# Optimization experiments

Measured on AMD Instinct MI355X. Metric: run time of the kernel, lower is better.

## Reference

```python
import numpy as np
import jax, jax.numpy as jnp
from jax import lax

D_MODEL = 1024
BATCH = 2
SEQ = 8192
DEPTH = 2

HEAD_DIM = 64
ROPE_THETA = 10000.0
RMS_EPS = 1e-6
Q_BLOCK = 128
NEG_INF = -1e30
FORCE = 1e30

POOL_WINDOWS = (2, 4, 8, 16)
POOL_GROUPS = len(POOL_WINDOWS)
POOL_GROUP_DIM = D_MODEL // 16
POOL_DIM = POOL_GROUPS * POOL_GROUP_DIM
POOL_MAXW = max(POOL_WINDOWS)

NSA_HEADS = D_MODEL // 128
NSA_KV_GROUPS = 2
NSA_HPG = NSA_HEADS // NSA_KV_GROUPS
NSA_DIM = NSA_HEADS * HEAD_DIM
NSA_KV_DIM = NSA_KV_GROUPS * HEAD_DIM
CMP_BLOCK = 32
CMP_STRIDE = 16
CMP_HIDDEN = 256
SEL_BLOCK = 64
SEL_COUNT = 16
WINDOW = 512

MOBA_HEADS = 4
MOBA_DIM = MOBA_HEADS * HEAD_DIM
MOBA_BLOCK = 256
MOBA_TOPK = 3

D_FF = ((8 * D_MODEL + 3 * 256 - 1) // (3 * 256)) * 256

IN_SIZES = (POOL_DIM, NSA_DIM, 6 * NSA_KV_DIM, 3 * NSA_HEADS, 3 * MOBA_DIM, 3 * D_MODEL)
IN_COLS = sum(IN_SIZES)


def rms_norm(x, g):
    xf = x.astype(jnp.float32)
    y = xf * lax.rsqrt(jnp.mean(xf * xf, axis=-1, keepdims=True) + RMS_EPS)
    return (y * g.astype(jnp.float32)).astype(x.dtype)


def rope_tables(seq):
    pos = jnp.arange(seq, dtype=jnp.float32)
    inv_freq = ROPE_THETA ** (-jnp.arange(0, HEAD_DIM, 2, dtype=jnp.float32) / HEAD_DIM)
    ang = pos[:, None] * inv_freq[None, :]
    return jnp.cos(ang), jnp.sin(ang)


def apply_rope(x, cos, sin):
    half = HEAD_DIM // 2
    x1, x2 = x[..., :half], x[..., half:]
    c = cos[:, None, :].astype(x.dtype)
    s = sin[:, None, :].astype(x.dtype)
    return jnp.concatenate([x1 * c - x2 * s, x2 * c + x1 * s], axis=-1)


def masked_softmax(scores, mask):
    s = jnp.where(mask, scores.astype(jnp.float32), NEG_INF)
    m = jnp.max(s, axis=-1, keepdims=True)
    p = jnp.exp(s - m) * mask
    return p / jnp.maximum(jnp.sum(p, axis=-1, keepdims=True), 1e-30)


def pool_mixer(u, pool_w, pool_scale):
    B, S, C = u.shape
    uf = u.astype(jnp.float32)
    csum = jnp.concatenate([jnp.zeros((B, POOL_MAXW, C), jnp.float32), jnp.cumsum(uf, axis=1)], axis=1)
    t = jnp.arange(S)
    pooled = []
    for gi, w in enumerate(POOL_WINDOWS):
        sl = slice(gi * POOL_GROUP_DIM, (gi + 1) * POOL_GROUP_DIM)
        total = csum[:, POOL_MAXW:POOL_MAXW + S, sl] - csum[:, POOL_MAXW - w:POOL_MAXW - w + S, sl]
        count = jnp.minimum(t + 1, w).astype(jnp.float32)
        pooled.append(total / count[None, :, None])
    d = jnp.concatenate(pooled, axis=-1) - uf
    d = d.reshape(B, S, POOL_GROUPS, POOL_GROUP_DIM)
    y = jnp.einsum("bsgc,gce->bsge", d, pool_w.astype(jnp.float32)).reshape(B, S, C)
    return (y * pool_scale.astype(jnp.float32)).astype(u.dtype)


def nsa_compress(kv, pos_emb, w1, b1, w2, b2):
    B, S, G, D = kv.shape
    n_cmp = (S - CMP_BLOCK) // CMP_STRIDE + 1
    idx = jnp.arange(n_cmp)[:, None] * CMP_STRIDE + jnp.arange(CMP_BLOCK)[None, :]
    blocks = kv[:, idx] + pos_emb[:, None, :]
    flat = blocks.transpose(0, 1, 3, 2, 4).reshape(B, n_cmp, G, CMP_BLOCK * D)
    hid = jax.nn.gelu(flat @ w1 + b1)
    return hid @ w2 + b2


def nsa_mixer(q, k_cmp, v_cmp, k_sel, v_sel, k_win, v_win, gate_logits, cmp_pos, cmp_w1, cmp_b1, cmp_w2, cmp_b2):
    B, S = q.shape[0], q.shape[1]
    G, Hg, D = NSA_KV_GROUPS, NSA_HPG, HEAD_DIM
    scale = HEAD_DIM ** -0.5
    qg = q.reshape(B, S, G, Hg, D)
    kc = nsa_compress(k_cmp, cmp_pos[0], cmp_w1[0], cmp_b1[0], cmp_w2[0], cmp_b2[0])
    vc = nsa_compress(v_cmp, cmp_pos[1], cmp_w1[1], cmp_b1[1], cmp_w2[1], cmp_b2[1])
    n_cmp = kc.shape[1]
    n_sel = S // SEL_BLOCK
    n_top = min(SEL_COUNT, n_sel)
    ratio = SEL_BLOCK // CMP_STRIDE
    overlap = CMP_BLOCK // CMP_STRIDE
    agg_w = np.convolve(np.ones(ratio), np.ones(overlap))
    pad_front = overlap - 1
    pad_back = ratio * n_sel + len(agg_w) - 1 - pad_front - n_cmp
    cmp_end = jnp.arange(n_cmp) * CMP_STRIDE + CMP_BLOCK - 1
    k_sel_blk = k_sel.transpose(0, 2, 1, 3).reshape(B, G, n_sel, SEL_BLOCK, D)
    v_sel_blk = v_sel.transpose(0, 2, 1, 3).reshape(B, G, n_sel, SEL_BLOCK, D)
    k_win_pad = jnp.pad(k_win, ((0, 0), (WINDOW, 0), (0, 0), (0, 0)))
    v_win_pad = jnp.pad(v_win, ((0, 0), (WINDOW, 0), (0, 0), (0, 0)))
    b_idx = jnp.arange(B)[:, None, None, None]
    g_idx = jnp.arange(G)[None, :, None, None]
    blk = jnp.arange(n_sel)

    def chunk(c):
        q0 = c * Q_BLOCK
        tq = q0 + jnp.arange(Q_BLOCK)
        qc = lax.dynamic_slice_in_dim(qg, q0, Q_BLOCK, axis=1)
        s_cmp = jnp.einsum("bqghd,bngd->bghqn", qc, kc) * scale
        p_cmp = masked_softmax(s_cmp, cmp_end[None, :] <= tq[:, None])
        o_cmp = jnp.einsum("bghqn,bngd->bqghd", p_cmp.astype(vc.dtype), vc)
        p_grp = jnp.sum(p_cmp, axis=2)
        p_pad = jnp.pad(p_grp, ((0, 0), (0, 0), (0, 0), (pad_front, pad_back)))
        p_slc = sum(float(agg_w[w]) * p_pad[..., w:w + ratio * n_sel:ratio] for w in range(len(agg_w)))
        cur = tq // SEL_BLOCK
        started = blk[None, :] <= cur[:, None]
        forced = (blk[None, :] == 0) | (blk[None, :] == cur[:, None]) | (blk[None, :] == cur[:, None] - 1)
        s_slc = jnp.where(forced, FORCE, jnp.where(started, p_slc, NEG_INF))
        _, sel = lax.top_k(s_slc, n_top)
        kb = k_sel_blk[b_idx, g_idx, sel].reshape(B, G, Q_BLOCK, n_top * SEL_BLOCK, D)
        vb = v_sel_blk[b_idx, g_idx, sel].reshape(B, G, Q_BLOCK, n_top * SEL_BLOCK, D)
        kpos = (sel[..., None] * SEL_BLOCK + jnp.arange(SEL_BLOCK)).reshape(B, G, Q_BLOCK, n_top * SEL_BLOCK)
        m_sel = (kpos <= tq[:, None])[:, :, None]
        s_sel = jnp.einsum("bqghd,bgqnd->bghqn", qc, kb) * scale
        p_sel = masked_softmax(s_sel, m_sel)
        o_sel = jnp.einsum("bghqn,bgqnd->bqghd", p_sel.astype(vb.dtype), vb)
        kw = lax.dynamic_slice_in_dim(k_win_pad, q0, Q_BLOCK + WINDOW, axis=1)
        vw = lax.dynamic_slice_in_dim(v_win_pad, q0, Q_BLOCK + WINDOW, axis=1)
        kpos_w = q0 - WINDOW + jnp.arange(Q_BLOCK + WINDOW)
        m_win = (kpos_w[None, :] <= tq[:, None]) & (kpos_w[None, :] > tq[:, None] - WINDOW) & (kpos_w[None, :] >= 0)
        s_win = jnp.einsum("bqghd,bkgd->bghqk", qc, kw) * scale
        p_win = masked_softmax(s_win, m_win)
        o_win = jnp.einsum("bghqk,bkgd->bqghd", p_win.astype(vw.dtype), vw)
        return o_cmp, o_sel, o_win

    o_cmp, o_sel, o_win = lax.map(chunk, jnp.arange(S // Q_BLOCK))

    def unchunk(y):
        return jnp.moveaxis(y, 0, 1).reshape(B, S, NSA_HEADS, D)

    g = jax.nn.sigmoid(gate_logits)
    out = g[..., 0:1] * unchunk(o_cmp) + g[..., 1:2] * unchunk(o_sel) + g[..., 2:3] * unchunk(o_win)
    return out.reshape(B, S, NSA_DIM)


def moba_mixer(q, k, v):
    B, S, H, D = q.shape
    scale = HEAD_DIM ** -0.5
    n_blk = -(-S // MOBA_BLOCK)
    s_pad = n_blk * MOBA_BLOCK - S
    k_pad = jnp.pad(k, ((0, 0), (0, s_pad), (0, 0), (0, 0)))
    v_pad = jnp.pad(v, ((0, 0), (0, s_pad), (0, 0), (0, 0)))
    k_blk = k_pad.reshape(B, n_blk, MOBA_BLOCK, H, D).transpose(0, 3, 1, 2, 4)
    v_blk = v_pad.reshape(B, n_blk, MOBA_BLOCK, H, D).transpose(0, 3, 1, 2, 4)
    k_mean = jnp.mean(k_blk.astype(jnp.float32), axis=3).astype(k.dtype)
    n_top = max(1, min(MOBA_TOPK, n_blk - 1))
    b_idx = jnp.arange(B)[:, None, None, None]
    h_idx = jnp.arange(H)[None, :, None, None]
    blk = jnp.arange(n_blk)

    def chunk(c):
        q0 = c * Q_BLOCK
        tq = q0 + jnp.arange(Q_BLOCK)
        own = q0 // MOBA_BLOCK
        qc = lax.dynamic_slice_in_dim(q, q0, Q_BLOCK, axis=1)
        s_gate = jnp.einsum("bqhd,bhnd->bhqn", qc, k_mean).astype(jnp.float32)
        s_gate = jnp.where(blk < own, s_gate, NEG_INF)
        _, sel = lax.top_k(s_gate, n_top)
        sel_ok = sel < own
        kb = k_blk[b_idx, h_idx, sel].reshape(B, H, Q_BLOCK, n_top * MOBA_BLOCK, D)
        vb = v_blk[b_idx, h_idx, sel].reshape(B, H, Q_BLOCK, n_top * MOBA_BLOCK, D)
        s_sel = jnp.einsum("bqhd,bhqnd->bhqn", qc, kb) * scale
        m_sel = jnp.repeat(sel_ok, MOBA_BLOCK, axis=-1)
        ko = lax.dynamic_slice_in_dim(k_pad, own * MOBA_BLOCK, MOBA_BLOCK, axis=1)
        vo = lax.dynamic_slice_in_dim(v_pad, own * MOBA_BLOCK, MOBA_BLOCK, axis=1)
        s_own = jnp.einsum("bqhd,bkhd->bhqk", qc, ko) * scale
        kpos = own * MOBA_BLOCK + jnp.arange(MOBA_BLOCK)
        m_own = jnp.broadcast_to(kpos[None, :] <= tq[:, None], (B, H, Q_BLOCK, MOBA_BLOCK))
        p = masked_softmax(jnp.concatenate([s_sel, s_own], axis=-1),
                           jnp.concatenate([m_sel, m_own], axis=-1)).astype(v.dtype)
        n_s = n_top * MOBA_BLOCK
        return (jnp.einsum("bhqn,bhqnd->bqhd", p[..., :n_s], vb)
                + jnp.einsum("bhqk,bkhd->bqhd", p[..., n_s:], vo))

    out = lax.map(chunk, jnp.arange(S // Q_BLOCK))
    return jnp.moveaxis(out, 0, 1).reshape(B, S, H * D)


def setup_inputs(seed: int = 0) -> dict:
    key = jax.random.key(seed)
    ks = jax.random.split(key, 20)
    f32 = jnp.float32

    def nrm(k, shape, s):
        return jax.random.normal(k, shape, f32) * s

    return {
        "x": nrm(ks[0], (BATCH, SEQ, D_MODEL), 1.0),
        "attn_norm": 1.0 + nrm(ks[1], (DEPTH, D_MODEL), 0.05),
        "w_in": nrm(ks[2], (DEPTH, D_MODEL, IN_COLS), D_MODEL ** -0.5),
        "b_in": nrm(ks[3], (DEPTH, IN_COLS), 0.02),
        "pool_w": nrm(ks[4], (DEPTH, POOL_GROUPS, POOL_GROUP_DIM, POOL_GROUP_DIM), POOL_GROUP_DIM ** -0.5),
        "pool_scale": 1.0 + nrm(ks[5], (DEPTH, POOL_DIM), 0.05),
        "cmp_pos": nrm(ks[6], (DEPTH, 2, CMP_BLOCK, HEAD_DIM), 0.1),
        "cmp_w1": nrm(ks[7], (DEPTH, 2, CMP_BLOCK * HEAD_DIM, CMP_HIDDEN), (CMP_BLOCK * HEAD_DIM) ** -0.5),
        "cmp_b1": nrm(ks[8], (DEPTH, 2, CMP_HIDDEN), 0.02),
        "cmp_w2": nrm(ks[9], (DEPTH, 2, CMP_HIDDEN, HEAD_DIM), CMP_HIDDEN ** -0.5),
        "cmp_b2": nrm(ks[10], (DEPTH, 2, HEAD_DIM), 0.02),
        "w_br_pool": nrm(ks[11], (DEPTH, POOL_DIM, D_MODEL), POOL_DIM ** -0.5),
        "w_br_nsa": nrm(ks[12], (DEPTH, NSA_DIM, D_MODEL), NSA_DIM ** -0.5),
        "w_br_moba": nrm(ks[13], (DEPTH, MOBA_DIM, D_MODEL), MOBA_DIM ** -0.5),
        "w_out": nrm(ks[14], (DEPTH, D_MODEL, D_MODEL), D_MODEL ** -0.5),
# ... rest of the reference not shown
```

## Files before the change

kernel.hip:

```cpp
#include <hip/hip_runtime.h>
#include <hip/hip_cooperative_groups.h>
#include <cstdio>
#include <cstdint>
#include <cmath>
namespace cg = cooperative_groups;

#define LAS __attribute__((address_space(3)))
typedef unsigned short bf16_t;
typedef short bf16x8 __attribute__((ext_vector_type(8)));
typedef short s16x4 __attribute__((ext_vector_type(4)));
typedef float f32x2 __attribute__((ext_vector_type(2)));
typedef float f32x4 __attribute__((ext_vector_type(4)));
typedef float f32x16 __attribute__((ext_vector_type(16)));
typedef unsigned u32x4 __attribute__((ext_vector_type(4)));
typedef unsigned u32x2 __attribute__((ext_vector_type(2)));
typedef __bf16 bf16x2_t __attribute__((ext_vector_type(2)));

constexpr int SEQ = 8192, BATCH = 2, MTOK = BATCH * SEQ, DM = 1024, DEPTH = 2;
constexpr int IN_COLS = 5400, NIN = 5632, DFF = 2816, NGU = 5632;
constexpr float RMS_EPS = 1e-6f;
constexpr float QSCALE = 0.125f * 1.4426950408889634f;

__device__ __forceinline__ unsigned cvtpk(float lo, float hi) { f32x2 v = {lo, hi}; bf16x2_t b = __builtin_convertvector(v, bf16x2_t); return __builtin_bit_cast(unsigned, b); }
__device__ __forceinline__ float bflo(unsigned w) { return __uint_as_float(w << 16); }
// ... 265 lines not shown
constexpr int KCS = 1040, KSLOT = 8 * KCS, VSLOT = 8192;
constexpr int L_K0 = 0, L_K1 = KSLOT, L_V0 = 2 * KSLOT, L_V1 = 2 * KSLOT + VSLOT, L_WSF = 2 * KSLOT + 2 * VSLOT, L_PS = L_WSF + 8 * 256, L_MSK = L_PS + 64 * 128 * 4,
              L_UNI = L_MSK + 1024, L_LIST = L_UNI + 64, L_END = L_LIST + 512, L_OT = L_END + 64, L_TOTAL = L_OT + 8 * 8192;
#define LBAR() asm volatile("s_waitcnt lgkmcnt(0)\n\ts_barrier" ::: "memory")
#define LWAIT() asm volatile("s_waitcnt lgkmcnt(0)" ::: "memory")
__device__ __forceinline__ int crow(int r, int hi) { return (r & 3) + 8 * (r >> 2) + 4 * hi; }
__device__ __forceinline__ float swap_other(float v, int hi) { auto rr = __builtin_amdgcn_permlane32_swap(__float_as_uint(v), __float_as_uint(v), false, false); return __uint_as_float(hi ? rr[0] : rr[1]); }
__device__ __forceinline__ void qkt(f32x16& p0, f32x16& p1, const LAS char* Ks, const bf16x8* qr, int r32, int hi) {
    const LAS char* kb = Ks + hi * KCS + r32 * 16;
    p0 = f32x16{}; p1 = f32x16{};
#pragma unroll
    for (int d0 = 0; d0 < 4; ++d0) {
        const bf16x8 b0 = *(const LAS bf16x8*)(kb + d0 * 2 * KCS), b1 = *(const LAS bf16x8*)(kb + d0 * 2 * KCS + 512);
        p0 = __builtin_amdgcn_mfma_f32_32x32x16_bf16(b0, qr[d0], p0, 0, 0, 0); p1 = __builtin_amdgcn_mfma_f32_32x32x16_bf16(b1, qr[d0], p1, 0, 0, 0); }
}
__device__ __forceinline__ void pv(f32x16* o, int vb, bf16x8 pa0, bf16x8 pa1, bf16x8 pa2, bf16x8 pa3) {
#pragma unroll
    for (int d0 = 0; d0 < 2; ++d0) { s16x4 lo[4], hi[4];
#pragma unroll
        for (int ks = 0; ks < 4; ++ks) {
            asm volatile("ds_read_b64_tr_b16 %0,%1 offset:%c2" : "=&v"(lo[ks]) : "v"(vb), "i"(d0 * 4096 + ks * 1024) : "memory");
            asm volatile("ds_read_b64_tr_b16 %0,%1 offset:%c2" : "=&v"(hi[ks]) : "v"(vb), "i"(d0 * 4096 + ks * 1024 + 512) : "memory"); }
        asm volatile("s_waitcnt lgkmcnt(0)" ::: "memory"); __builtin_amdgcn_sched_barrier(0);
#define PK(k) (bf16x8){lo[k][0], lo[k][1], lo[k][2], lo[k][3], hi[k][0], hi[k][1], hi[k][2], hi[k][3]}
        o[d0] = __builtin_amdgcn_mfma_f32_32x32x16_bf16(pa0, PK(0), o[d0], 0, 0, 0);
        o[d0] = __builtin_amdgcn_mfma_f32_32x32x16_bf16(pa1, PK(1), o[d0], 0, 0, 0);
        o[d0] = __builtin_amdgcn_mfma_f32_32x32x16_bf16(pa2, PK(2), o[d0], 0, 0, 0);
        o[d0] = __builtin_amdgcn_mfma_f32_32x32x16_bf16(pa3, PK(3), o[d0], 0, 0, 0);
#undef PK
    }
}
__device__ __forceinline__ float rowmax(const f32x16& p0, const f32x16& p1, int hi) {
    float a = __builtin_fmaxf(p0[0], p1[0]);
#pragma unroll
    for (int r = 1; r < 16; ++r) a = __builtin_fmaxf(__builtin_fmaxf(a, p0[r]), p1[r]);
    return __builtin_fmaxf(a, swap_other(a, hi));
}
struct KVRegs { u32x4 k, v; };
__device__ __forceinline__ void tile_load(KVRegs& R, const bf16_t* K, const bf16_t* V, int tid) { R.k = *(const u32x4*)(K + tid * 8); R.v = *(const u32x4*)(V + tid * 8); }
__device__ __forceinline__ void tile_store(const KVRegs& R, LAS char* Ks, LAS char* Vs, int tid) {
    const int row = tid >> 3, c = tid & 7;
    *(LAS u32x4*)(Ks + c * KCS + row * 16) = R.k;
    *(LAS u32x4*)(Vs + (c >> 2) * 4096 + (row >> 4) * 1024 + (row & 15) * 64 + (c & 3) * 16) = R.v;
}
__device__ __forceinline__ void ps_accum(const f32x16 p, int jb, LAS float* ps_row, bool writer) {
// ... 4 lines not shown
        const int j = jb + 2 * rg;
        if (writer) { __hip_atomic_fetch_add(ps_row + j, a, __ATOMIC_RELAXED, __HIP_MEMORY_SCOPE_WORKGROUP); if (j + 1 < 128) __hip_atomic_fetch_add(ps_row + j + 1, bq, __ATOMIC_RELAXED, __HIP_MEMORY_SCOPE_WORKGROUP); }
    }
}
struct Ctx { LAS char* lds; LAS float* wsf; LAS float* otl; int tid, wid, lane, r32, hi, vbl; };
template <int MODE, class Src, class Msk>
__device__ __forceinline__ void run_branch(const Ctx& C, int nt, const Src& src, const Msk& msk, const bf16x8* qr, float& m, float& l, f32x16* o, float invl, LAS float* ps_row, bool ps_writer) {
    if (nt <= 0) return;
    KVRegs R; const bf16_t *kp, *vp;
    src(0, kp, vp); tile_load(R, kp, vp, C.tid);
    LBAR();
    for (int it = 0; it < nt; ++it) {
        LAS char* Ks = C.lds + ((it & 1) ? L_K1 : L_K0); LAS char* Vs = C.lds + ((it & 1) ? L_V1 : L_V0);
        tile_store(R, Ks, Vs, C.tid);
        if (it + 1 < nt) { src(it + 1, kp, vp); tile_load(R, kp, vp, C.tid); }
        LBAR();
        int klo, khi; const bool nm = msk(it, klo, khi);
        const bool kill = khi < klo;
        if (!__any(!kill)) continue;
        f32x16 p0, p1; qkt(p0, p1, Ks, qr, C.r32, C.hi);
        if (__any(nm && !kill)) {
#pragma unroll
            for (int r = 0; r < 16; ++r) { const int kv = crow(r, C.hi); if (kv < klo || kv > khi) p0[r] = -INFINITY; if (kv + 32 < klo || kv + 32 > khi) p1[r] = -INFINITY; }
        }
        if constexpr (MODE == 2) {
            const float sub = kill ? INFINITY : m;
#pragma unroll
            for (int r = 0; r < 16; ++r) { p0[r] = __builtin_amdgcn_exp2f(p0[r] - sub) * invl; p1[r] = __builtin_amdgcn_exp2f(p1[r] - sub) * invl; }
            ps_accum(p0, 16 * it + C.hi, ps_row, ps_writer); ps_accum(p1, 16 * it + 8 + C.hi, ps_row, ps_writer);
        } else {
            float rm = rowmax(p0, p1, C.hi); if (kill) rm = -INFINITY;
            const bool grow = rm > m + 8.0f;
            if (__any(grow)) {
                const float mn = grow ? rm : m, alpha = __builtin_amdgcn_exp2f(m - mn);
                l *= alpha; m = mn;
// ... 2 lines not shown
                    LWAIT();
#pragma unroll
                    for (int r = 0; r < 16; ++r) { const float f = C.wsf[crow(r, C.hi)]; o[0][r] *= f; o[1][r] *= f; }
                    LWAIT();
                }
            }
            const float sub = kill ? INFINITY : m;
            float s = 0.f;
#pragma unroll
            for (int r = 0; r < 16; ++r) { p0[r] = __builtin_amdgcn_exp2f(p0[r] - sub); p1[r] = __builtin_amdgcn_exp2f(p1[r] - sub); s += p0[r] + p1[r]; }
            l += s;
        }
        if constexpr (MODE != 0) {
            u32x4 w0 = {cvtpk(p0[0], p0[1]), cvtpk(p0[2], p0[3]), cvtpk(p0[4], p0[5]), cvtpk(p0[6], p0[7])}, w1 = {cvtpk(p0[8], p0[9]), cvtpk(p0[10], p0[11]), cvtpk(p0[12], p0[13]), cvtpk(p0[14], p0[15])};
            u32x4 w2 = {cvtpk(p1[0], p1[1]), cvtpk(p1[2], p1[3]), cvtpk(p1[4], p1[5]), cvtpk(p1[6], p1[7])}, w3 = {cvtpk(p1[8], p1[9]), cvtpk(p1[10], p1[11]), cvtpk(p1[12], p1[13]), cvtpk(p1[14], p1[15])};
            pv(o, (int)(unsigned)(uintptr_t)Vs + C.vbl, __builtin_bit_cast(bf16x8, w0), __builtin_bit_cast(bf16x8, w1), __builtin_bit_cast(bf16x8, w2), __builtin_bit_cast(bf16x8, w3));
        }
    }
}
template <bool FIRST> __device__ __forceinline__ void merge_branch(const Ctx& C, const f32x16* o, float factor) {
    if (C.hi == 0) C.wsf[C.r32] = factor;
    LWAIT();
#pragma unroll
    for (int r = 0; r < 16; ++r) { const float f = C.wsf[crow(r, C.hi)];
        if (FIRST) { C.otl[r * 64] = o[0][r] * f; C.otl[(16 + r) * 64] = o[1][r] * f; }
        else { C.otl[r * 64] += o[0][r] * f; C.otl[(16 + r) * 64] += o[1][r] * f; } }
    LWAIT();
}
struct Bufs { const bf16_t *Qn, *KV, *Mo, *KC, *KM, *Gn; bf16_t* Abr; };
constexpr size_t KV_STRIDE = (size_t)MTOK * 128, MO_STRIDE = (size_t)MTOK * 256;

// ... 15 lines not shown
    const bf16_t* kc = B.KC + (size_t)(0 * 4 + b * 2 + g) * 512 * 64; const bf16_t* vc = B.KC + (size_t)(1 * 4 + b * 2 + g) * 512 * 64;
    auto srcC = [&](int it, const bf16_t*& kp, const bf16_t*& vp) { kp = kc + (size_t)it * 4096; vp = vc + (size_t)it * 4096; };
    auto mskC = [&](int it, int& klo, int& khi) { klo = 0; khi = nv - 1 - 64 * it; return khi < 63; };
    float m = -1e30f, l = 0.f;
    run_branch<0>(C, ntc, srcC, mskC, qr, m, l, o, 0.f, nullptr, false);
    l += swap_other(l, hi);
    const float invl = l > 0.f ? 1.0f / l : 0.f;
    for (int e = C.tid; e < 64 * 128; e += 512) Ps[e] = 0.f;
    if (C.tid < 8) Uni[C.tid] = 0u;
    o[0] = f32x16{}; o[1] = f32x16{};
    run_branch<2>(C, ntc, srcC, mskC, qr, m, l, o, invl, Ps + qi * 128, hh == 0);
    merge_branch<true>(C, o, g0);
    LBAR();
    {
        const int nf = cur == 0 ? 1 : (cur == 1 ? 2 : 3), kp_ = 16 - nf, lane = C.lane;
        for (int qq = 0; qq < 8; ++qq) {
            const int q = 8 * wid + qq; LAS float* ps = Ps + q * 128;
            const int j0 = lane, j1 = lane + 64;
            const bool f0 = (j0 == 0 || j0 == cur || j0 == cur - 1) && j0 <= cur, f1 = (j1 == cur || j1 == cur - 1) && j1 <= cur;
            const bool va0 = j0 <= cur && !f0, va1 = j1 <= cur && !f1;
            const float v0 = va0 ? ps[j0] : -1.f, v1 = va1 ? ps[j1] : -1.f;
            int r0 = 0, r1 = 0;
            for (int e = 1; e <= cur; ++e) {
                float ve = ps[e]; if (e == cur || e == cur - 1) ve = -2.f;
                r0 += (ve > v0 || (ve == v0 && e < j0)) ? 1 : 0; r1 += (ve > v1 || (ve == v1 && e < j1)) ? 1 : 0;
            }
            const bool s0 = f0 || (va0 && r0 < kp_), s1 = f1 || (va1 && r1 < kp_);
            const unsigned long long b0 = __ballot(s0), b1 = __ballot(s1);
            if (lane == 0) { Mk[q * 4 + 0] = (unsigned)b0; Mk[q * 4 + 1] = (unsigned)(b0 >> 32); Mk[q * 4 + 2] = (unsigned)b1; Mk[q * 4 + 3] = (unsigned)(b1 >> 32);
                __hip_atomic_fetch_or(&Uni[0], (unsigned)b0, __ATOMIC_RELAXED, __HIP_MEMORY_SCOPE_WORKGROUP); __hip_atomic_fetch_or(&Uni[1], (unsigned)(b0 >> 32), __ATOMIC_RELAXED, __HIP_MEMORY_SCOPE_WORKGROUP); __hip_atomic_fetch_or(&Uni[2], (unsigned)b1, __ATOMIC_RELAXED, __HIP_MEMORY_SCOPE_WORKGROUP); __hip_atomic_fetch_or(&Uni[3], (unsigned)(b1 >> 32), __ATOMIC_RELAXED, __HIP_MEMORY_SCOPE_WORKGROUP); }
        }
    }
// ... 131 lines not shown
            const unsigned tg = og / nx;
            if (og + 1u == (tg + 1u) * nx) xb_add(&bar[XB_TOPGEN], 1u);
            else XB_SPIN(xb_ld(&bar[XB_TOPGEN]) == tg, bar);
            __builtin_amdgcn_fence(__ATOMIC_ACQUIRE, "agent");
            xb_add(&bar[XB_XGEN(b.x)], 1u);
            asm volatile("s_waitcnt vmcnt(0)" ::: "memory");
        } else {
            XB_SPIN(xb_ld(&bar[XB_XGEN(b.x)]) == gen, bar);
            __builtin_amdgcn_fence(__ATOMIC_ACQUIRE, "agent");
            asm volatile("s_waitcnt vmcnt(0)" ::: "memory");
        }
    }
    __syncthreads();
}

constexpr size_t MiB = 1u << 20;
constexpr size_t WS_CTL = 0, WS_ORDER = 4096, WS_BAR = 8192;
constexpr size_t WS_W = 1 * MiB, OFF_WIN = 0, OFF_WGU = 11 * MiB, OFF_WD = 22 * MiB, OFF_WBR = 28 * MiB, OFF_WOUT = 30 * MiB, OFF_W1 = 32 * MiB, OFF_W2 = 34 * MiB,
                 OFF_BIN = 34 * MiB + 65536, OFF_CB1 = OFF_BIN + 32768  , OFF_CB2 = OFF_CB1 + 65536;
constexpr size_t WS_TAB = 36 * MiB, WS_SSP = 38 * MiB, WS_KC = 39 * MiB, WS_KM = 39 * MiB + 512 * 1024, WS_GN = 40 * MiB, WS_XB = 42 * MiB, WS_BIG = 74 * MiB,
                 WS_U = 170 * MiB, WS_QN = 178 * MiB, WS_KV = 194 * MiB, WS_MO = 218 * MiB, WS_MRG = 178 * MiB, WS_END = 242 * MiB;
constexpr int LDS_BYTES = 147456;

__device__ __forceinline__ int dint(int pos) { return (pos >> 1) + 32 * (pos & 1); }
__device__ __forceinline__ int in_orig(int c) {
    if (c < 256) return c;
    if (c < 768) { const int c2 = c - 256; return 256 + (c2 >> 6) * 64 + dint(c2 & 63); }
    if (c < 1536) { const int c2 = c - 768, tt = c2 >> 8, bj = (c2 >> 7) & 1, g = (c2 >> 6) & 1, pos = c2 & 63; return 768 + (2 * tt + bj) * 128 + g * 64 + (bj == 0 ? dint(pos) : pos); }
    if (c < 2304) { const int c2 = c - 1536, part = c2 >> 8, h = (c2 >> 6) & 3, pos = c2 & 63; return 1560 + part * 256 + h * 64 + (part < 2 ? dint(pos) : pos); }
    if (c < 5376) return 2328 + (c - 2304);
// ... 18 lines not shown

__device__ __forceinline__ void phase0(ArgsP a, int l, LAS unsigned char* lds, int tid, int lane, int wave, int gw, int NGW) {
    unsigned char* ws = a->ws;
    LAS float* scr = (LAS float*)(lds + wave * 8704);
    const float* attn_norm = a->in[1] + (size_t)l * DM; const float* w_in = a->in[2] + (size_t)l * DM * IN_COLS; const float* b_in = a->in[3] + (size_t)l * IN_COLS;
    const float* pool_w = a->in[4] + (size_t)l * 4 * 64 * 64; const float* pool_scale = a->in[5] + (size_t)l * 256; const float* cmp_pos = a->in[6] + (size_t)l * 2 * 32 * 64;
    const float* cmp_w1 = a->in[7] + (size_t)l * 2 * 2048 * 256; const float* cmp_b1 = a->in[8] + (size_t)l * 2 * 256; const float* cmp_w2 = a->in[9] + (size_t)l * 2 * 256 * 64; const float* cmp_b2 = a->in[10] + (size_t)l * 2 * 64;
    const float* w_br_pool = a->in[11] + (size_t)l * 256 * DM; const float* w_br_nsa = a->in[12] + (size_t)l * 512 * DM; const float* w_br_moba = a->in[13] + (size_t)l * 256 * DM;
    const float* w_out = a->in[14] + (size_t)l * DM * DM; const float* ffn_norm = a->in[15] + (size_t)l * DM; const float* w_gate = a->in[16] + (size_t)l * DM * DFF; const float* w_up = a->in[17] + (size_t)l * DM * DFF;
    const float* w_down = a->in[18] + (size_t)l * DFF * DM;
    bf16_t* Win = (bf16_t*)(ws + WS_W + OFF_WIN); bf16_t* Wgu = (bf16_t*)(ws + WS_W + OFF_WGU); bf16_t* Wd = (bf16_t*)(ws + WS_W + OFF_WD); bf16_t* Wbr = (bf16_t*)(ws + WS_W + OFF_WBR);
    bf16_t* Wout = (bf16_t*)(ws + WS_W + OFF_WOUT); bf16_t* W1t = (bf16_t*)(ws + WS_W + OFF_W1); bf16_t* W2t = (bf16_t*)(ws + WS_W + OFF_W2);
    float* bin = (float*)(ws + WS_W + OFF_BIN); float* cb1 = (float*)(ws + WS_W + OFF_CB1); float* cb2 = (float*)(ws + WS_W + OFF_CB2);
    constexpr int I_A = 16 * 176, I_B = 16 * 176, I_C = 44 * 32, I_D = 16 * 32, I_E = 16 * 32, I_F = 2 * 32 * 8, I_G = 2 * 4 * 2;
    constexpr int NITEMS = I_A + I_B + I_C + I_D + I_E + I_F + I_G;
    for (int it = gw; it < NITEMS; it += NGW) {
        int r = it;
        if (r < I_A) { const int kb = r / 176, nb = r % 176; cvt_tile(scr, lane, 64 * kb, 32 * nb, Win, DM, [&](int k, int n) { const int o = in_orig(n); return o >= 0 ? w_in[(size_t)k * IN_COLS + o] * attn_norm[k] : 0.f; }); continue; } r -= I_A;
        if (r < I_B) { const int kb = r / 176, nb = r % 176; cvt_tile(scr, lane, 64 * kb, 32 * nb, Wgu, DM, [&](int k, int n) { const int j = (n >> 8) * 128 + (n & 127); const float* s = ((n >> 7) & 1) ? w_up : w_gate; return s[(size_t)k * DFF + j] * ffn_norm[k]; }); continue; } r -= I_B;
        if (r < I_C) { const int kb = r / 32, nb = r % 32; cvt_tile(scr, lane, 64 * kb, 32 * nb, Wd, DFF, [&](int k, int n) { return w_down[(size_t)k * DM + n]; }); continue; } r -= I_C;
        if (r < I_D) { const int kb = r / 32, nb = r % 32; cvt_tile(scr, lane, 64 * kb, 32 * nb, Wout, DM, [&](int k, int n) { return w_out[(size_t)k * DM + n]; }); continue; } r -= I_D;
        if (r < I_E) { const int kb = r / 32, nb = r % 32;
            if (kb < 4) { }
            else if (kb < 12) cvt_tile(scr, lane, 64 * kb, 32 * nb, Wbr, DM, [&](int k, int n) { return w_br_nsa[(size_t)(k - 256) * DM + n]; });
            else cvt_tile(scr, lane, 64 * kb, 32 * nb, Wbr, DM, [&](int k, int n) { return w_br_moba[(size_t)(k - 768) * DM + n]; });
            continue; } r -= I_E;
        if (r < I_F) { const int kv = r >> 8, kb = (r >> 3) & 31, nb = r & 7; const float* w1 = cmp_w1 + (size_t)kv * 2048 * 256;
            cvt_tile(scr, lane, 64 * kb, 32 * nb, W1t + (size_t)kv * 256 * 2048, 2048, [&](int k, int n) { const int pos = k & 63, d = kv == 0 ? dint(pos) : pos; return w1[(size_t)((k & ~63) + d) * 256 + n]; }); continue; } r -= I_F;
        { const int kv = r >> 3, kb = (r >> 1) & 3, nb = r & 1; const float* w2 = cmp_w2 + (size_t)kv * 256 * 64;
            cvt_tile(scr, lane, 64 * kb, 32 * nb, W2t + (size_t)kv * 64 * 256, 256, [&](int k, int n) { return w2[(size_t)k * 64 + (kv == 0 ? dint(n) : n)]; }); }
    }
    const int gt = gw * 64 + lane, NGT = NGW * 64;
    for (int c = gt; c < NIN; c += NGT) { const int o = in_orig(c); bin[c] = o >= 0 ? b_in[o] : 0.f; }
// ... 1 lines not shown
        float s = c == 0 ? cmp_b1[kv * 256 + n] : 0.f;
#pragma unroll 16
        for (int k = 0; k < 64; ++k) s += pe[k] * w1[(size_t)k * 256];
        cb1[idx] = s; }
    for (int idx = gt; idx < 256 * DM; idx += NGT) { const int k = idx >> 10, n = idx & 1023, g64 = k & ~63; float s = 0.f;
#pragma unroll 16
        for (int j = 0; j < 64; ++j) s += pool_w[k * 64 + j] * pool_scale[g64 + j] * w_br_pool[(size_t)(g64 + j) * DM + n];
        Wbr[(size_t)n * DM + k] = (bf16_t)(cvtpk(s, 0.f) & 0xffffu); }
    for (int e = gt; e < 128; e += NGT) { const int kv = e >> 6, n = e & 63; cb2[e] = cmp_b2[kv * 64 + (kv == 0 ? dint(n) : n)]; }
    if (l == 0) {
        float* tab = (float*)(ws + WS_TAB);
        for (int e = gt; e < SEQ * 32; e += NGT) { const int t = e >> 5, f = e & 31; const float inv = powf(10000.0f, -(float)(2 * f) / 64.0f); const float ang = (float)t * inv;
            const double ad = (double)ang, kq = rint(ad * 0.15915494309189535); double rr = fma(-kq, 6.283185307179586, ad); rr = fma(-kq, 2.4492935982947064e-16, rr);
            const float rf = (float)rr; tab[2 * e] = __cosf(rf); tab[2 * e + 1] = __sinf(rf); }
        const float* x = a->in[0]; bf16_t* xb = (bf16_t*)(ws + WS_XB); float* ssp = (float*)(ws + WS_SSP);
        for (int m = gw; m < MTOK; m += NGW) { const f32x4* xr = (const f32x4*)(x + (size_t)m * DM) + lane; f32x4 v[4]; float s = 0.f;
#pragma unroll
            for (int j = 0; j < 4; ++j) { v[j] = xr[64 * j]; s += (v[j][0] * v[j][0] + v[j][1] * v[j][1]) + (v[j][2] * v[j][2] + v[j][3] * v[j][3]); }
#pragma unroll
            for (int o = 1; o < 64; o <<= 1) s += __shfl_xor(s, o);
            u32x2* o8 = (u32x2*)(xb + (size_t)m * DM) + lane;
#pragma unroll
            for (int j = 0; j < 4; ++j) o8[64 * j] = (u32x2){cvtpk(v[j][0], v[j][1]), cvtpk(v[j][2], v[j][3])};
            if (lane < 16) ssp[(size_t)m * 16 + lane] = lane == 0 ? s : 0.f; }
        int* order = (int*)(ws + WS_ORDER);
        if (gt < 768) { auto cost = [](int id) { return id < 512 ? 9 * (id & 127) + 80 : 32 * ((id - 512) & 31) + 32; }; const int mc = cost(gt); int rk = 0;
            for (int j = 0; j < 768; ++j) { const int cj = cost(j); rk += (cj > mc || (cj == mc && j < gt)) ? 1 : 0; }
            order[rk] = gt; }
    }
}
__device__ __forceinline__ float gelu_tanh(float x) { const float u = 0.7978845608028654f * (x + 0.044715f * x * x * x); const float th = 1.f - 2.f * __builtin_amdgcn_rcpf(1.f + __expf(2.f * u)); return 0.5f * x * (1.f + th); }
__device__ __forceinline__ void phase2(ArgsP a, LAS unsigned char* lds, int tid, int lane, int wave, int G) {
    unsigned char* ws = a->ws;
    const bf16_t* KV = (const bf16_t*)(ws + WS_KV); const bf16_t* W1t = (const bf16_t*)(ws + WS_W + OFF_W1); const bf16_t* W2t = (const bf16_t*)(ws + WS_W + OFF_W2);
    const float* cb1 = (const float*)(ws + WS_W + OFF_CB1); const float* cb2 = (const float*)(ws + WS_W + OFF_CB2);
    bf16_t* KC = (bf16_t*)(ws + WS_KC);
    LAS bf16_t* hid = (LAS bf16_t*)lds;
    const int arow = lane & 15, kq = lane >> 4;
    for (int task = blockIdx.x; task < 256; task += G) {
        const int kv = task >> 7, bgi = (task >> 5) & 3, nt = task & 31;
        const bf16_t* src = KV + (size_t)kv * att::KV_STRIDE + (size_t)bgi * SEQ * 64;
        const int nrow = 16 * nt + arow, neff = nrow < 510 ? nrow : 510;
        const bf16_t* ap = src + (size_t)neff * 1024 + kq * 8;
        const bf16_t* bp0 = W1t + (size_t)kv * 256 * 2048 + (size_t)(32 * wave + arow) * 2048 + kq * 8; const bf16_t* bp1 = bp0 + 16 * 2048;
        f32x4 c0 = {0.f, 0.f, 0.f, 0.f}, c1 = {0.f, 0.f, 0.f, 0.f};
#pragma unroll 4
        for (int ks = 0; ks < 64; ++ks) { const bf16x8 av = *(const bf16x8*)(ap + ks * 32), b0 = *(const bf16x8*)(bp0 + ks * 32), b1 = *(const bf16x8*)(bp1 + ks * 32);
            c0 = __builtin_amdgcn_mfma_f32_16x16x32_bf16(av, b0, c0, 0, 0, 0); c1 = __builtin_amdgcn_mfma_f32_16x16x32_bf16(av, b1, c1, 0, 0, 0); }
        { const int col0 = 32 * wave + arow; float bb0 = 0.f, bb1 = 0.f;
#pragma unroll 8
          for (int c = 0; c < 32; ++c) { bb0 += cb1[c * 512 + kv * 256 + col0]; bb1 += cb1[c * 512 + kv * 256 + col0 + 16]; }
#pragma unroll
          for (int j = 0; j < 4; ++j) { const int row = kq * 4 + j; hid[row * 264 + col0] = (bf16_t)(cvtpk(gelu_tanh(c0[j] + bb0), 0.f) & 0xffffu); hid[row * 264 + col0 + 16] = (bf16_t)(cvtpk(gelu_tanh(c1[j] + bb1), 0.f) & 0xffffu); } }
        LBAR();
        if (wave < 4) {
            const bf16_t* bp = W2t + (size_t)kv * 64 * 256 + (size_t)(16 * wave + arow) * 256 + kq * 8; f32x4 c = {0.f, 0.f, 0.f, 0.f};
#pragma unroll
            for (int ks = 0; ks < 8; ++ks) { const bf16x8 av = *(const LAS bf16x8*)(hid + arow * 264 + kq * 8 + ks * 32), bv = *(const bf16x8*)(bp + ks * 32); c = __builtin_amdgcn_mfma_f32_16x16x32_bf16(av, bv, c, 0, 0, 0); }
            const int col = 16 * wave + arow; const float bb = cb2[kv * 64 + col];
#pragma unroll
            for (int j = 0; j < 4; ++j) { const int n = 16 * nt + kq * 4 + j; KC[((size_t)(kv * 4 + bgi) * 512 + n) * 64 + col] = n < 511 ? (bf16_t)(cvtpk(c[j] + bb, 0.f) & 0xffffu) : (bf16_t)0; }
// ... 45 lines not shown
    bf16_t* XB = (bf16_t*)(ws + WS_XB); bf16_t* BIG = (bf16_t*)(ws + WS_BIG); bf16_t* MRG = (bf16_t*)(ws + WS_MRG); (void)ctl; (void)ssp; (void)tab; (void)XB; (void)BIG; (void)MRG;
    XcdBarrier xbar = xcd_barrier_post((unsigned*)(ap0->ws + WS_BAR), bst);
    bool first_sync = true;
#define GRID_SYNC() do { if (first_sync) { grid.sync(); first_sync = false; } else xcd_barrier(xbar); } while (0)
    for (int l = 0; l < DEPTH; ++l) {
        int tid_ = threadIdx.x; asm volatile("" : "+v"(tid_));
        const int tid = tid_, lane = tid & 63, wave = __builtin_amdgcn_readfirstlane(tid >> 6), gw = blockIdx.x * 8 + wave, NGW = G * 8;
        for (int rep = 0; rep < ((DUP & 1) ? 2 : 1); ++rep) { PHASE_ARGS phase0(a_, l, lds, tid, lane, wave, gw, NGW); }
        GRID_SYNC();
        for (int rep = 0; rep < ((DUP & 2) ? 2 : 1); ++rep) { PHASE_ARGS pg8::Gemm g{XB, (const bf16_t*)(ws + WS_W + OFF_WIN), MTOK, NIN, DM}; pg8::StaticOrder S; S.init(MTOK, NIN, G, (int)blockIdx.x);
          EpiInProj E{ssp, (const float*)(ws + WS_W + OFF_BIN), tab, (bf16_t*)(ws + WS_U), (bf16_t*)(ws + WS_QN), (bf16_t*)(ws + WS_KV), (bf16_t*)(ws + WS_MO), BIG, (bf16_t*)(ws + WS_GN)};
          pg8::gemm_phase(lds, g, S, E); }
        GRID_SYNC();
        for (int rep = 0; rep < ((DUP & 4) ? 2 : 1); ++rep) { PHASE_ARGS phase2(a_, lds, tid, lane, wave, G); }
        GRID_SYNC();
        for (int rep = 0; rep < ((DUP & 8) ? 2 : 1); ++rep) { PHASE_ARGS att::Ctx C; C.lds = (LAS char*)lds; C.wsf = (LAS float*)(lds + att::L_WSF) + wave * 64; C.otl = (LAS float*)(lds + att::L_OT) + wave * 2048 + lane; C.tid = tid; C.wid = wave; C.lane = lane; C.r32 = lane & 31; C.hi = lane >> 5;
          C.vbl = ((lane >> 4) & 1) * 32 + (lane & 3) * 8 + (4 * (lane >> 5) + ((lane & 15) >> 2)) * 64;
          att::Bufs B{(const bf16_t*)(ws + WS_QN), (const bf16_t*)(ws + WS_KV), (const bf16_t*)(ws + WS_MO), (const bf16_t*)(ws + WS_KC), (const bf16_t*)(ws + WS_KM), (const bf16_t*)(ws + WS_GN), XB};
          const int* order = (const int*)(ws + WS_ORDER); LAS int* slot = (LAS int*)(lds + att::L_END);
          for (;;) {
              LBAR();
              if (tid == 0) slot[0] = (int)atomicAdd(ctl + l + 2 * rep, 1u);
              LBAR();
              const int item = slot[0];
              if (item >= 768) break;
              const int id = order[item];
              if (id < 512) att::nsa_item(C, B, id >> 8, (id >> 7) & 1, id & 127);
              else { const int x = id - 512; att::moba_item(C, B, x >> 7, (x >> 5) & 3, x & 31); }
          } }
        GRID_SYNC();
        for (int rep = 0; rep < ((DUP & 16) ? 2 : 1); ++rep) { PHASE_ARGS pg8::Gemm g{XB, (const bf16_t*)(ws + WS_W + OFF_WBR), MTOK, DM, DM}; pg8::StaticOrder S; S.init(MTOK, DM, G, (int)blockIdx.x);
          EpiBranch E{BIG, MRG}; pg8::gemm_phase(lds, g, S, E); }
        GRID_SYNC();
        { PHASE_ARGS pg8::Gemm g{MRG, (const bf16_t*)(ws + WS_W + OFF_WOUT), MTOK, DM, DM}; pg8::StaticOrder S; S.init(MTOK, DM, G, (int)blockIdx.x);
          float* outp = a_->out; EpiResid E{l == 0 ? a_->in[0] : outp, outp, XB, ssp}; pg8::gemm_phase(lds, g, S, E); }
        GRID_SYNC();
        for (int rep = 0; rep < ((DUP & 64) ? 2 : 1); ++rep) { PHASE_ARGS pg8::Gemm g{XB, (const bf16_t*)(ws + WS_W + OFF_WGU), MTOK, NGU, DM}; pg8::StaticOrder S; S.init(MTOK, NGU, G, (int)blockIdx.x);
          EpiSwiGLU E{ssp, BIG}; pg8::gemm_phase(lds, g, S, E); }
        GRID_SYNC();
        { PHASE_ARGS pg8::Gemm g{BIG, (const bf16_t*)(ws + WS_W + OFF_WD), MTOK, DM, DFF}; pg8::StaticOrder S; S.init(MTOK, DM, G, (int)blockIdx.x);
          float* outp = a_->out; EpiResid E{outp, outp, XB, ssp}; pg8::gemm_phase(lds, g, S, E); }
        GRID_SYNC();
    }
    { PHASE_ARGS const float* fn = a_->in[19]; float* outp = a_->out; const int lane = threadIdx.x & 63, gw = blockIdx.x * 8 + (threadIdx.x >> 6), NGW = G * 8;
// ... 25 lines not shown
```

Baseline: 2.592 ms.

## Prefetch V fragments early, interleave PV MFMAs, tweak priorities and unrolls

In the attention loop, the transposed V reads are now issued right after QK^T, so their LDS latency overlaps the softmax math. The PV MFMAs are interleaved across the two output accumulators under raised wave priority, and the mask computation moves ahead of the barrier. The change also raises priority for half the waves in the attention phase and rebuilds the per-item context inside the loop to reduce register pressure. Smaller edits batch two rows per wave in the input conversion, unroll the compression MLP loop further, make one weight load branch-free, and add a DUP debug default. Holding all eight V fragments live costs extra VGPRs and could hurt occupancy.

Result: no change. 2.573 ms (-0.8%).

```diff
diff --git a/kernel.hip b/kernel.hip
--- a/kernel.hip
+++ b/kernel.hip
@@ -303,21 +303,28 @@
         const bf16x8 b0 = *(const LAS bf16x8*)(kb + d0 * 2 * KCS), b1 = *(const LAS bf16x8*)(kb + d0 * 2 * KCS + 512);
         p0 = __builtin_amdgcn_mfma_f32_32x32x16_bf16(b0, qr[d0], p0, 0, 0, 0); p1 = __builtin_amdgcn_mfma_f32_32x32x16_bf16(b1, qr[d0], p1, 0, 0, 0); }
 }
-__device__ __forceinline__ void pv(f32x16* o, int vb, bf16x8 pa0, bf16x8 pa1, bf16x8 pa2, bf16x8 pa3) {
-#pragma unroll
-    for (int d0 = 0; d0 < 2; ++d0) { s16x4 lo[4], hi[4];
-#pragma unroll
-        for (int ks = 0; ks < 4; ++ks) {
-            asm volatile("ds_read_b64_tr_b16 %0,%1 offset:%c2" : "=&v"(lo[ks]) : "v"(vb), "i"(d0 * 4096 + ks * 1024) : "memory");
-            asm volatile("ds_read_b64_tr_b16 %0,%1 offset:%c2" : "=&v"(hi[ks]) : "v"(vb), "i"(d0 * 4096 + ks * 1024 + 512) : "memory"); }
-        asm volatile("s_waitcnt lgkmcnt(0)" ::: "memory"); __builtin_amdgcn_sched_barrier(0);
-#define PK(k) (bf16x8){lo[k][0], lo[k][1], lo[k][2], lo[k][3], hi[k][0], hi[k][1], hi[k][2], hi[k][3]}
-        o[d0] = __builtin_amdgcn_mfma_f32_32x32x16_bf16(pa0, PK(0), o[d0], 0, 0, 0);
-        o[d0] = __builtin_amdgcn_mfma_f32_32x32x16_bf16(pa1, PK(1), o[d0], 0, 0, 0);
-        o[d0] = __builtin_amdgcn_mfma_f32_32x32x16_bf16(pa2, PK(2), o[d0], 0, 0, 0);
-        o[d0] = __builtin_amdgcn_mfma_f32_32x32x16_bf16(pa3, PK(3), o[d0], 0, 0, 0);
+struct VFrag { s16x4 lo[8], hi[8]; };
+typedef short v4i16_t __attribute__((ext_vector_type(4)));
+__device__ __forceinline__ s16x4 vtr(const LAS char* p) { return __builtin_bit_cast(s16x4, __builtin_amdgcn_ds_read_tr16_b64_v4i16((LAS v4i16_t*)p)); }
+__device__ __forceinline__ void v_issue(VFrag& F, const LAS char* vp) {
+#pragma unroll
+    for (int d0 = 0; d0 < 2; ++d0)
+#pragma unroll
+        for (int ks = 0; ks < 4; ++ks) { F.lo[d0 * 4 + ks] = vtr(vp + d0 * 4096 + ks * 1024); F.hi[d0 * 4 + ks] = vtr(vp + d0 * 4096 + ks * 1024 + 512); }
+}
+__device__ __forceinline__ void pv(f32x16* o, VFrag& F, bf16x8 pa0, bf16x8 pa1, bf16x8 pa2, bf16x8 pa3) {
+#define PK(k) (bf16x8){F.lo[k][0], F.lo[k][1], F.lo[k][2], F.lo[k][3], F.hi[k][0], F.hi[k][1], F.hi[k][2], F.hi[k][3]}
+    __builtin_amdgcn_s_setprio(1);
+    o[0] = __builtin_amdgcn_mfma_f32_32x32x16_bf16(pa0, PK(0), o[0], 0, 0, 0);
+    o[1] = __builtin_amdgcn_mfma_f32_32x32x16_bf16(pa0, PK(4), o[1], 0, 0, 0);
+    o[0] = __builtin_amdgcn_mfma_f32_32x32x16_bf16(pa1, PK(1), o[0], 0, 0, 0);
+    o[1] = __builtin_amdgcn_mfma_f32_32x32x16_bf16(pa1, PK(5), o[1], 0, 0, 0);
+    o[0] = __builtin_amdgcn_mfma_f32_32x32x16_bf16(pa2, PK(2), o[0], 0, 0, 0);
+    o[1] = __builtin_amdgcn_mfma_f32_32x32x16_bf16(pa2, PK(6), o[1], 0, 0, 0);
+    o[0] = __builtin_amdgcn_mfma_f32_32x32x16_bf16(pa3, PK(3), o[0], 0, 0, 0);
+    o[1] = __builtin_amdgcn_mfma_f32_32x32x16_bf16(pa3, PK(7), o[1], 0, 0, 0);
+    __builtin_amdgcn_s_setprio(0);
 #undef PK
-    }
 }
 __device__ __forceinline__ float rowmax(const f32x16& p0, const f32x16& p1, int hi) {
     float a = __builtin_fmaxf(p0[0], p1[0]);
@@ -352,11 +359,12 @@
         LAS char* Ks = C.lds + ((it & 1) ? L_K1 : L_K0); LAS char* Vs = C.lds + ((it & 1) ? L_V1 : L_V0);
         tile_store(R, Ks, Vs, C.tid);
         if (it + 1 < nt) { src(it + 1, kp, vp); tile_load(R, kp, vp, C.tid); }
+        int klo, khi; const bool nm = msk(it, klo, khi);
         LBAR();
-        int klo, khi; const bool nm = msk(it, klo, khi);
         const bool kill = khi < klo;
         if (!__any(!kill)) continue;
         f32x16 p0, p1; qkt(p0, p1, Ks, qr, C.r32, C.hi);
+        VFrag VF; if constexpr (MODE != 0) v_issue(VF, Vs + C.vbl);
         if (__any(nm && !kill)) {
 #pragma unroll
             for (int r = 0; r < 16; ++r) { const int kv = crow(r, C.hi); if (kv < klo || kv > khi) p0[r] = -INFINITY; if (kv + 32 < klo || kv + 32 > khi) p1[r] = -INFINITY; }
@@ -389,7 +397,7 @@
         if constexpr (MODE != 0) {
             u32x4 w0 = {cvtpk(p0[0], p0[1]), cvtpk(p0[2], p0[3]), cvtpk(p0[4], p0[5]), cvtpk(p0[6], p0[7])}, w1 = {cvtpk(p0[8], p0[9]), cvtpk(p0[10], p0[11]), cvtpk(p0[12], p0[13]), cvtpk(p0[14], p0[15])};
             u32x4 w2 = {cvtpk(p1[0], p1[1]), cvtpk(p1[2], p1[3]), cvtpk(p1[4], p1[5]), cvtpk(p1[6], p1[7])}, w3 = {cvtpk(p1[8], p1[9]), cvtpk(p1[10], p1[11]), cvtpk(p1[12], p1[13]), cvtpk(p1[14], p1[15])};
-            pv(o, (int)(unsigned)(uintptr_t)Vs + C.vbl, __builtin_bit_cast(bf16x8, w0), __builtin_bit_cast(bf16x8, w1), __builtin_bit_cast(bf16x8, w2), __builtin_bit_cast(bf16x8, w3));
+            pv(o, VF, __builtin_bit_cast(bf16x8, w0), __builtin_bit_cast(bf16x8, w1), __builtin_bit_cast(bf16x8, w2), __builtin_bit_cast(bf16x8, w3));
         }
     }
 }
@@ -435,8 +443,9 @@
     LBAR();
     {
         const int nf = cur == 0 ? 1 : (cur == 1 ? 2 : 3), kp_ = 16 - nf, lane = C.lane;
+#pragma unroll 1
         for (int qq = 0; qq < 8; ++qq) {
-            const int q = 8 * wid + qq; LAS float* ps = Ps + q * 128;
+            int q = 8 * wid + qq; asm volatile("" : "+s"(q)); LAS float* ps = Ps + q * 128;
             const int j0 = lane, j1 = lane + 64;
             const bool f0 = (j0 == 0 || j0 == cur || j0 == cur - 1) && j0 <= cur, f1 = (j1 == cur || j1 == cur - 1) && j1 <= cur;
             const bool va0 = j0 <= cur && !f0, va1 = j1 <= cur && !f1;
@@ -598,6 +607,9 @@
     __syncthreads();
 }
 
+#ifndef DUP
+#define DUP 0
+#endif
 constexpr size_t MiB = 1u << 20;
 constexpr size_t WS_CTL = 0, WS_ORDER = 4096, WS_BAR = 8192;
 constexpr size_t WS_W = 1 * MiB, OFF_WIN = 0, OFF_WGU = 11 * MiB, OFF_WD = 22 * MiB, OFF_WBR = 28 * MiB, OFF_WOUT = 30 * MiB, OFF_W1 = 32 * MiB, OFF_W2 = 34 * MiB,
@@ -646,9 +658,10 @@
     float* bin = (float*)(ws + WS_W + OFF_BIN); float* cb1 = (float*)(ws + WS_W + OFF_CB1); float* cb2 = (float*)(ws + WS_W + OFF_CB2);
     constexpr int I_A = 16 * 176, I_B = 16 * 176, I_C = 44 * 32, I_D = 16 * 32, I_E = 16 * 32, I_F = 2 * 32 * 8, I_G = 2 * 4 * 2;
     constexpr int NITEMS = I_A + I_B + I_C + I_D + I_E + I_F + I_G;
+    for (int rep_ = 0; rep_ < ((DUP & 256) ? 2 : 1); ++rep_)
     for (int it = gw; it < NITEMS; it += NGW) {
         int r = it;
-        if (r < I_A) { const int kb = r / 176, nb = r % 176; cvt_tile(scr, lane, 64 * kb, 32 * nb, Win, DM, [&](int k, int n) { const int o = in_orig(n); return o >= 0 ? w_in[(size_t)k * IN_COLS + o] * attn_norm[k] : 0.f; }); continue; } r -= I_A;
+        if (r < I_A) { const int kb = r / 176, nb = r % 176; cvt_tile(scr, lane, 64 * kb, 32 * nb, Win, DM, [&](int k, int n) { const int o = in_orig(n); const float v = w_in[(size_t)k * IN_COLS + (o >= 0 ? o : 0)] * attn_norm[k]; return o >= 0 ? v : 0.f; }); continue; } r -= I_A;
         if (r < I_B) { const int kb = r / 176, nb = r % 176; cvt_tile(scr, lane, 64 * kb, 32 * nb, Wgu, DM, [&](int k, int n) { const int j = (n >> 8) * 128 + (n & 127); const float* s = ((n >> 7) & 1) ? w_up : w_gate; return s[(size_t)k * DFF + j] * ffn_norm[k]; }); continue; } r -= I_B;
         if (r < I_C) { const int kb = r / 32, nb = r % 32; cvt_tile(scr, lane, 64 * kb, 32 * nb, Wd, DFF, [&](int k, int n) { return w_down[(size_t)k * DM + n]; }); continue; } r -= I_C;
         if (r < I_D) { const int kb = r / 32, nb = r % 32; cvt_tile(scr, lane, 64 * kb, 32 * nb, Wout, DM, [&](int k, int n) { return w_out[(size_t)k * DM + n]; }); continue; } r -= I_D;
@@ -680,15 +693,21 @@
             const double ad = (double)ang, kq = rint(ad * 0.15915494309189535); double rr = fma(-kq, 6.283185307179586, ad); rr = fma(-kq, 2.4492935982947064e-16, rr);
             const float rf = (float)rr; tab[2 * e] = __cosf(rf); tab[2 * e + 1] = __sinf(rf); }
         const float* x = a->in[0]; bf16_t* xb = (bf16_t*)(ws + WS_XB); float* ssp = (float*)(ws + WS_SSP);
-        for (int m = gw; m < MTOK; m += NGW) { const f32x4* xr = (const f32x4*)(x + (size_t)m * DM) + lane; f32x4 v[4]; float s = 0.f;
-#pragma unroll
-            for (int j = 0; j < 4; ++j) { v[j] = xr[64 * j]; s += (v[j][0] * v[j][0] + v[j][1] * v[j][1]) + (v[j][2] * v[j][2] + v[j][3] * v[j][3]); }
-#pragma unroll
-            for (int o = 1; o < 64; o <<= 1) s += __shfl_xor(s, o);
-            u32x2* o8 = (u32x2*)(xb + (size_t)m * DM) + lane;
-#pragma unroll
-            for (int j = 0; j < 4; ++j) o8[64 * j] = (u32x2){cvtpk(v[j][0], v[j][1]), cvtpk(v[j][2], v[j][3])};
-            if (lane < 16) ssp[(size_t)m * 16 + lane] = lane == 0 ? s : 0.f; }
+        for (int m0 = 2 * gw; m0 < MTOK; m0 += 2 * NGW) { f32x4 v[2][4]; float s[2] = {0.f, 0.f};
+#pragma unroll
+            for (int q = 0; q < 2; ++q) { const f32x4* xr = (const f32x4*)(x + (size_t)(m0 + q) * DM) + lane;
+#pragma unroll
+                for (int j = 0; j < 4; ++j) v[q][j] = xr[64 * j]; }
+#pragma unroll
+            for (int q = 0; q < 2; ++q) {
+#pragma unroll
+                for (int j = 0; j < 4; ++j) s[q] += (v[q][j][0] * v[q][j][0] + v[q][j][1] * v[q][j][1]) + (v[q][j][2] * v[q][j][2] + v[q][j][3] * v[q][j][3]);
+#pragma unroll
+                for (int o = 1; o < 64; o <<= 1) s[q] += __shfl_xor(s[q], o);
+                u32x2* o8 = (u32x2*)(xb + (size_t)(m0 + q) * DM) + lane;
+#pragma unroll
+                for (int j = 0; j < 4; ++j) o8[64 * j] = (u32x2){cvtpk(v[q][j][0], v[q][j][1]), cvtpk(v[q][j][2], v[q][j][3])};
+                if (lane < 16) ssp[(size_t)(m0 + q) * 16 + lane] = lane == 0 ? s[q] : 0.f; } }
         int* order = (int*)(ws + WS_ORDER);
         if (gt < 768) { auto cost = [](int id) { return id < 512 ? 9 * (id & 127) + 80 : 32 * ((id - 512) & 31) + 32; }; const int mc = cost(gt); int rk = 0;
             for (int j = 0; j < 768; ++j) { const int cj = cost(j); rk += (cj > mc || (cj == mc && j < gt)) ? 1 : 0; }
@@ -710,7 +729,7 @@
         const bf16_t* ap = src + (size_t)neff * 1024 + kq * 8;
         const bf16_t* bp0 = W1t + (size_t)kv * 256 * 2048 + (size_t)(32 * wave + arow) * 2048 + kq * 8; const bf16_t* bp1 = bp0 + 16 * 2048;
         f32x4 c0 = {0.f, 0.f, 0.f, 0.f}, c1 = {0.f, 0.f, 0.f, 0.f};
-#pragma unroll 4
+#pragma unroll 8
         for (int ks = 0; ks < 64; ++ks) { const bf16x8 av = *(const bf16x8*)(ap + ks * 32), b0 = *(const bf16x8*)(bp0 + ks * 32), b1 = *(const bf16x8*)(bp1 + ks * 32);
             c0 = __builtin_amdgcn_mfma_f32_16x16x32_bf16(av, b0, c0, 0, 0, 0); c1 = __builtin_amdgcn_mfma_f32_16x16x32_bf16(av, b1, c1, 0, 0, 0); }
         { const int col0 = 32 * wave + arow; float bb0 = 0.f, bb1 = 0.f;
@@ -786,10 +805,10 @@
         GRID_SYNC();
         for (int rep = 0; rep < ((DUP & 4) ? 2 : 1); ++rep) { PHASE_ARGS phase2(a_, lds, tid, lane, wave, G); }
         GRID_SYNC();
-        for (int rep = 0; rep < ((DUP & 8) ? 2 : 1); ++rep) { PHASE_ARGS att::Ctx C; C.lds = (LAS char*)lds; C.wsf = (LAS float*)(lds + att::L_WSF) + wave * 64; C.otl = (LAS float*)(lds + att::L_OT) + wave * 2048 + lane; C.tid = tid; C.wid = wave; C.lane = lane; C.r32 = lane & 31; C.hi = lane >> 5;
-          C.vbl = ((lane >> 4) & 1) * 32 + (lane & 3) * 8 + (4 * (lane >> 5) + ((lane & 15) >> 2)) * 64;
+        for (int rep = 0; rep < ((DUP & 8) ? 2 : 1); ++rep) { PHASE_ARGS
           att::Bufs B{(const bf16_t*)(ws + WS_QN), (const bf16_t*)(ws + WS_KV), (const bf16_t*)(ws + WS_MO), (const bf16_t*)(ws + WS_KC), (const bf16_t*)(ws + WS_KM), (const bf16_t*)(ws + WS_GN), XB};
           const int* order = (const int*)(ws + WS_ORDER); LAS int* slot = (LAS int*)(lds + att::L_END);
+          if (wave >= 4) __builtin_amdgcn_s_setprio(1);
           for (;;) {
               LBAR();
               if (tid == 0) slot[0] = (int)atomicAdd(ctl + l + 2 * rep, 1u);
@@ -797,9 +816,14 @@
               const int item = slot[0];
               if (item >= 768) break;
               const int id = order[item];
+              int tl = threadIdx.x; asm volatile("" : "+v"(tl));
+              const int tid = tl, lane = tid & 63, wave = __builtin_amdgcn_readfirstlane(tid >> 6);
+              att::Ctx C; C.lds = (LAS char*)lds; C.wsf = (LAS float*)(lds + att::L_WSF) + wave * 64; C.otl = (LAS float*)(lds + att::L_OT) + wave * 2048 + lane; C.tid = tid; C.wid = wave; C.lane = lane; C.r32 = lane & 31; C.hi = lane >> 5;
+              C.vbl = ((lane >> 4) & 1) * 32 + (lane & 3) * 8 + (4 * (lane >> 5) + ((lane & 15) >> 2)) * 64;
               if (id < 512) att::nsa_item(C, B, id >> 8, (id >> 7) & 1, id & 127);
               else { const int x = id - 512; att::moba_item(C, B, x >> 7, (x >> 5) & 3, x & 31); }
-          } }
+          }
+          __builtin_amdgcn_s_setprio(0); }
         GRID_SYNC();
         for (int rep = 0; rep < ((DUP & 16) ? 2 : 1); ++rep) { PHASE_ARGS pg8::Gemm g{XB, (const bf16_t*)(ws + WS_W + OFF_WBR), MTOK, DM, DM}; pg8::StaticOrder S; S.init(MTOK, DM, G, (int)blockIdx.x);
           EpiBranch E{BIG, MRG}; pg8::gemm_phase(lds, g, S, E); }
```
